# Optimization experiments

Measured on AMD Instinct MI355X. Metric: run time of the kernel, lower is better.

Reference implementation:

```python
"""Hybrid decoder layer with parallel head groups (Hymba-style integration).

One layer (DEPTH = 1) over the residual stream x: (BATCH, SEQ, D_MODEL) float32.
  h   = RMSNorm(x)
  P   = h @ w_in            single combined input projection, columns partitioned into
        [NSA q | NSA k/v for compressed, selected, window branches | NSA branch gates | gMLP u,v]
  A   = native sparse attention head group (16 query heads, 4 KV groups, ALiBi, QK-norm)
  Bm  = chunked gMLP spatial-gating head group (8 channel groups, causal 128x128 mixing per group)
  x   = x + concat(A, Bm) @ w_out
  x   = x + ConvFFN(RMSNorm(x))   gated MLP with causal depthwise conv (width 3) before the activation
Output: (BATCH, SEQ, D_MODEL).
"""
import numpy as np
import jax
import jax.numpy as jnp
from jax import lax

D_MODEL = 2048
BATCH = 4
SEQ = 4096
DEPTH = 1

D_MIX = D_MODEL
NSA_HEADS = 16
NSA_KV_GROUPS = 4
NSA_REP = NSA_HEADS // NSA_KV_GROUPS
HEAD_DIM = 64
NSA_WIDTH = NSA_HEADS * HEAD_DIM
GMLP_WIDTH = D_MIX - NSA_WIDTH
GMLP_GROUPS = 8
GMLP_GROUP_DIM = GMLP_WIDTH // GMLP_GROUPS
GMLP_CHUNK = 128
CMP_BLOCK = 32
CMP_STRIDE = 16
CMP_HIDDEN = 256
SEL_BLOCK = 64
SEL_TOPK = 16
WINDOW = 512
Q_BLOCK = 128
N_BRANCH = 3
Q_COLS = NSA_WIDTH
KV_COLS = NSA_KV_GROUPS * HEAD_DIM
GATE_COLS = NSA_HEADS * N_BRANCH
IN_COLS = Q_COLS + 6 * KV_COLS + GATE_COLS + 2 * GMLP_WIDTH
D_FF = 5632
CONV_WIDTH = 3
NORM_EPS = 1e-6
LN_EPS = 1e-5
NEG_BIG = -1e30
SEL_BIG = 1e9


def _rms_norm(x, w):
    xf = x.astype(jnp.float32)
    y = xf * lax.rsqrt(jnp.mean(xf * xf, axis=-1, keepdims=True) + NORM_EPS)
    return (y * w.astype(jnp.float32)).astype(x.dtype)


def _layer_norm(x, w, b):
    xf = x.astype(jnp.float32)
    mu = jnp.mean(xf, axis=-1, keepdims=True)
    var = jnp.mean(jnp.square(xf - mu), axis=-1, keepdims=True)
    y = (xf - mu) * lax.rsqrt(var + LN_EPS)
    return (y * w.astype(jnp.float32) + b.astype(jnp.float32)).astype(x.dtype)


def _masked_softmax(s, mask):
    s = jnp.where(mask, s, NEG_BIG)
    m = jnp.max(s, axis=-1, keepdims=True)
    e = jnp.where(mask, jnp.exp(s - m), 0.0)
    return e / jnp.maximum(jnp.sum(e, axis=-1, keepdims=True), 1e-30)


def _alibi_slopes(n):
    return np.power(2.0, -8.0 * np.arange(1, n + 1) / n).astype(np.float32)


def _cmp_sel_overlap(n_cmp, n_sel):
    start = np.arange(n_cmp)[:, None] * CMP_STRIDE
    s0 = np.arange(n_sel)[None, :] * SEL_BLOCK
    return ((start < s0 + SEL_BLOCK) & (start + CMP_BLOCK > s0)).astype(np.float32)


def _compress(raw, idx, pos, w1, w2):
    blk = raw[:, idx] + pos[None, None, :, None, :]
    b, n, l, g, d = blk.shape
    blk = blk.transpose(0, 3, 1, 2, 4).reshape(b, g, n, l * d)
    return jax.nn.gelu(blk @ w1) @ w2


def _nsa(q, kc_raw, vc_raw, ks, vs, kw, vw, gate_logits, q_norm_w, k_norm_w, cmp_pos, cmp_w1, cmp_w2):
    B, T, _ = q.shape
    G, R, Dh = NSA_KV_GROUPS, NSA_REP, HEAD_DIM
    n_cmp = (T - CMP_BLOCK) // CMP_STRIDE + 1
    n_sel = T // SEL_BLOCK
    k_sel = min(SEL_TOPK, n_sel)
    n_qb = T // Q_BLOCK

    q = _rms_norm(q.reshape(B, T, NSA_HEADS, Dh), q_norm_w) * (Dh ** -0.5)
    q = q.reshape(B, T, G, R, Dh).transpose(0, 2, 3, 1, 4)
    gates = jax.nn.sigmoid(gate_logits.astype(jnp.float32))
    gates = gates.reshape(B, T, G, R, N_BRANCH).transpose(0, 2, 3, 1, 4)

    def kv_heads(a):
        return a.reshape(B, T, G, Dh)

    idx_c = np.arange(n_cmp)[:, None] * CMP_STRIDE + np.arange(CMP_BLOCK)[None, :]
    kc = _rms_norm(_compress(kv_heads(kc_raw), idx_c, cmp_pos[0], cmp_w1[0], cmp_w2[0]), k_norm_w[0])
    vc = _compress(kv_heads(vc_raw), idx_c, cmp_pos[1], cmp_w1[1], cmp_w2[1])
    cmp_end = jnp.asarray(idx_c[:, -1].astype(np.int32))
    cmp_center = jnp.asarray(idx_c.mean(axis=1).astype(np.float32))
    overlap = jnp.asarray(_cmp_sel_overlap(n_cmp, n_sel))

    ks = _rms_norm(kv_heads(ks), k_norm_w[1]).transpose(0, 2, 1, 3).reshape(B, G, n_sel, SEL_BLOCK, Dh)
    vs = kv_heads(vs).transpose(0, 2, 1, 3).reshape(B, G, n_sel, SEL_BLOCK, Dh)

    pad = ((0, 0), (0, 0), (WINDOW, 0), (0, 0))
    kw = jnp.pad(_rms_norm(kv_heads(kw), k_norm_w[2]).transpose(0, 2, 1, 3), pad)
    vw = jnp.pad(kv_heads(vw).transpose(0, 2, 1, 3), pad)

    slopes = jnp.asarray(_alibi_slopes(NSA_HEADS).reshape(G, R))[None, :, :, None, None]
    b_idx = jnp.arange(B)[:, None, None, None]
    g_idx = jnp.arange(G)[None, :, None, None]
    sel_off = jnp.arange(SEL_BLOCK, dtype=jnp.int32)
    win_off = jnp.arange(WINDOW + Q_BLOCK, dtype=jnp.int32)
    blk_ids = jnp.arange(n_sel, dtype=jnp.int32)

    def attend_block(qb):
        q0 = qb * Q_BLOCK
        qblk = lax.dynamic_slice_in_dim(q, q0, Q_BLOCK, axis=3)
        gblk = lax.dynamic_slice_in_dim(gates, q0, Q_BLOCK, axis=3)
        t = q0 + jnp.arange(Q_BLOCK, dtype=jnp.int32)
        tf = t.astype(jnp.float32)

        s_c = jnp.einsum('bgrqd,bgnd->bgrqn', qblk, kc).astype(jnp.float32)
        s_c = s_c - slopes * (tf[:, None] - cmp_center[None, :])
        p_c = _masked_softmax(s_c, cmp_end[None, :] <= t[:, None])
        o_c = jnp.einsum('bgrqn,bgnd->bgrqd', p_c.astype(vc.dtype), vc)

        imp = jnp.einsum('bgrqn,nj->bgqj', p_c, overlap)
        cur = t[:, None] // SEL_BLOCK
        valid = blk_ids[None, :] <= cur
        forced = (blk_ids[None, :] == 0) | (blk_ids[None, :] == cur) | (blk_ids[None, :] == cur - 1)
        score = jnp.where(valid, jnp.where(forced, SEL_BIG, imp), -SEL_BIG)
        top_val, top_idx = lax.top_k(score, k_sel)
        kg = ks[b_idx, g_idx, top_idx]
        vg = vs[b_idx, g_idx, top_idx]
        pos = top_idx[..., None] * SEL_BLOCK + sel_off
        m_s = (top_val > -0.5 * SEL_BIG)[..., None] & (pos <= t[:, None, None])
        s_s = jnp.einsum('bgrqd,bgqkld->bgrqkl', qblk, kg).astype(jnp.float32)
        s_s = s_s - slopes[..., None] * (tf[:, None, None] - pos.astype(jnp.float32))[:, :, None]
        n_keys = k_sel * SEL_BLOCK
        p_s = _masked_softmax(s_s.reshape(B, G, R, Q_BLOCK, n_keys),
                              m_s.reshape(B, G, 1, Q_BLOCK, n_keys)).reshape(s_s.shape)
        o_s = jnp.einsum('bgrqkl,bgqkld->bgrqd', p_s.astype(vg.dtype), vg)

        kwb = lax.dynamic_slice_in_dim(kw, q0, WINDOW + Q_BLOCK, axis=2)
        vwb = lax.dynamic_slice_in_dim(vw, q0, WINDOW + Q_BLOCK, axis=2)
        posw = q0 - WINDOW + win_off
        dist = t[:, None] - posw[None, :]
        m_w = (posw[None, :] >= 0) & (dist >= 0) & (dist < WINDOW)
        s_w = jnp.einsum('bgrqd,bgkd->bgrqk', qblk, kwb).astype(jnp.float32)
        s_w = s_w - slopes * dist.astype(jnp.float32)
        p_w = _masked_softmax(s_w, m_w)
        o_w = jnp.einsum('bgrqk,bgkd->bgrqd', p_w.astype(vwb.dtype), vwb)

        o = gblk[..., 0:1] * o_c + gblk[..., 1:2] * o_s + gblk[..., 2:3] * o_w
        return o.astype(q.dtype)

    out = lax.map(attend_block, jnp.arange(n_qb, dtype=jnp.int32))
    return out.transpose(1, 0, 4, 2, 3, 5).reshape(B, T, NSA_WIDTH)


def _spatial_gating(z, ln_w, ln_b, sw, sb):
    B, T, _ = z.shape
    u, v = jnp.split(jax.nn.gelu(z), 2, axis=-1)
    v = _layer_norm(v, ln_w, ln_b)
    v = v.reshape(B, T // GMLP_CHUNK, GMLP_CHUNK, GMLP_GROUPS, GMLP_GROUP_DIM)
    causal = jnp.tril(jnp.ones((GMLP_CHUNK, GMLP_CHUNK), dtype=bool))
    w = jnp.where(causal[None], sw, jnp.zeros_like(sw))
    v_mix = jnp.einsum('gts,bnsgc->bntgc', w, v) + sb.T[None, None, :, :, None]
    return u * v_mix.reshape(B, T, GMLP_WIDTH)


def _conv_ffn(x, w_up, conv_w, conv_b, w_down):
    h = x @ w_up
    T = h.shape[1]
    hp = jnp.pad(h, ((0, 0), (CONV_WIDTH - 1, 0), (0, 0)))
    h = conv_b + sum(conv_w[k] * hp[:, k:k + T] for k in range(CONV_WIDTH))
    gate, up = jnp.split(h, 2, axis=-1)
    return (jax.nn.silu(gate) * up) @ w_down


def setup_inputs(seed: int = 0) -> dict:
    key = jax.random.key(seed)
    ks = jax.random.split(key, 18)
    f32 = jnp.float32
    nrm = lambda k, shape, s: jax.random.normal(k, shape, f32) * s
    return {
        "x": nrm(ks[0], (BATCH, SEQ, D_MODEL), 1.0),
        "attn_norm_w": 1.0 + nrm(ks[1], (D_MODEL,), 0.02),
        "w_in": nrm(ks[2], (D_MODEL, IN_COLS), D_MODEL ** -0.5),
        "q_norm_w": 1.0 + nrm(ks[3], (HEAD_DIM,), 0.02),
        "k_norm_w": 1.0 + nrm(ks[4], (N_BRANCH, HEAD_DIM), 0.02),
        "cmp_pos": nrm(ks[5], (2, CMP_BLOCK, HEAD_DIM), 0.1),
        "cmp_w1": nrm(ks[6], (2, CMP_BLOCK * HEAD_DIM, CMP_HIDDEN), (CMP_BLOCK * HEAD_DIM) ** -0.5),
        "cmp_w2": nrm(ks[7], (2, CMP_HIDDEN, HEAD_DIM), CMP_HIDDEN ** -0.5),
        "gmlp_ln_w": 1.0 + nrm(ks[8], (GMLP_WIDTH,), 0.02),
        "gmlp_ln_b": nrm(ks[9], (GMLP_WIDTH,), 0.02),
        "spatial_w": nrm(ks[10], (GMLP_GROUPS, GMLP_CHUNK, GMLP_CHUNK), 0.5 * GMLP_CHUNK ** -0.5),
        "spatial_b": 1.0 + nrm(ks[11], (GMLP_GROUPS, GMLP_CHUNK), 0.1),
        "w_out": nrm(ks[12], (D_MIX, D_MODEL), D_MIX ** -0.5),
        "ffn_norm_w": 1.0 + nrm(ks[13], (D_MODEL,), 0.02),
        "w_up": nrm(ks[14], (D_MODEL, 2 * D_FF), D_MODEL ** -0.5),
        "conv_w": nrm(ks[15], (CONV_WIDTH, 2 * D_FF), CONV_WIDTH ** -0.5),
        "conv_b": nrm(ks[16], (2 * D_FF,), 0.02),
        "w_down": nrm(ks[17], (D_FF, D_MODEL), D_FF ** -0.5),
    }


def reference(x, attn_norm_w, w_in, q_norm_w, k_norm_w, cmp_pos, cmp_w1, cmp_w2, gmlp_ln_w, gmlp_ln_b,
              spatial_w, spatial_b, w_out, ffn_norm_w, w_up, conv_w, conv_b, w_down):
    splits = [int(c) for c in np.cumsum([Q_COLS] + [KV_COLS] * 6 + [GATE_COLS])]
    for _ in range(DEPTH):
        h = _rms_norm(x, attn_norm_w)
        proj = h @ w_in
        q, kc, vc, ksl, vsl, kwn, vwn, gl, z = jnp.split(proj, splits, axis=-1)
        a = _nsa(q, kc, vc, ksl, vsl, kwn, vwn, gl, q_norm_w, k_norm_w, cmp_pos, cmp_w1, cmp_w2)
        b = _spatial_gating(z, gmlp_ln_w, gmlp_ln_b, spatial_w, spatial_b)
        x = x + jnp.concatenate([a, b], axis=-1) @ w_out
        x = x + _conv_ffn(_rms_norm(x, ffn_norm_w), w_up, conv_w, conv_b, w_down)
    return x
```

## Files before the change

kernel.hip:

```cpp
#include <hip/hip_runtime.h>
#include <cstdio>
#include <cstdint>

constexpr int D_MODEL = 2048, BATCH = 4, SEQ = 4096, MTOK = BATCH * SEQ;
constexpr int IN_COLS = 4656, NPROJ = 4864;
constexpr int D_FF = 5632, N_UP = 2 * D_FF;
constexpr int NBG = 16;
constexpr size_t KVSZ = (size_t)NBG * SEQ * 64;
constexpr float LOG2E = 1.4426950408889634f;

constexpr size_t MiB = 1u << 20;
constexpr size_t WS_CTL = 0;
constexpr size_t WS_WIN = 1 * MiB, WS_WOUT = 20 * MiB, WS_WUP = 28 * MiB, WS_WDOWN = 72 * MiB, WS_W1C = 94 * MiB;
constexpr size_t WS_SMALL = 96 * MiB;
constexpr size_t SM_BIASP = 0, SM_BIAS1 = 65536, SM_R2 = 131072, SM_W2T = 196608  , SM_SWB = 262144  ;
constexpr size_t WS_XN = 97 * MiB;
constexpr size_t WS_Q = 161 * MiB;
constexpr size_t WS_KV6 = 193 * MiB;
constexpr size_t WS_U = 241 * MiB, WS_GV = 273 * MiB;
constexpr size_t WS_GATES = 305 * MiB;
constexpr size_t WS_VSTAT = 308 * MiB;
constexpr size_t WS_KC = 310 * MiB, WS_VC = 310 * MiB + 524288;
constexpr size_t WS_HC = 311 * MiB;
constexpr size_t WS_AB = 315 * MiB;
// ... 145 lines not shown
    static constexpr bool PERM = true, AFTER_DRAIN = false;
    bf16_t* HC; const float* bias1;
    __device__ __forceinline__ void operator()(const f32x4 (&acc)[2][2][4][2], const Unit& u, int wr, int wc, int fr, int fq) const {
        const int row0 = u.pm * BM + wr * 64 + fr, col0 = wc * 32 + 8 * fq;
        f32x4 bv[2][2];
#pragma unroll
        for (int bj = 0; bj < 2; ++bj)
#pragma unroll
            for (int n = 0; n < 2; ++n) bv[bj][n] = *(const f32x4*)(bias1 + u.pn * 256 + col0 + bj * HALF + 4 * n);
#pragma unroll
        for (int ai = 0; ai < 2; ++ai)
#pragma unroll
            for (int m = 0; m < 4; ++m) { bf16_t* rowp = HC + (size_t)(row0 + ai * HALF + m * 16) * 256 + col0;
#pragma unroll
                for (int bj = 0; bj < 2; ++bj) { f32x4 v0 = acc[ai][bj][m][0] + bv[bj][0], v1 = acc[ai][bj][m][1] + bv[bj][1];
#pragma unroll
                    for (int e = 0; e < 4; ++e) { v0[e] = gelu_tanh(v0[e]); v1[e] = gelu_tanh(v1[e]); }
                    u32x4 o; o.x = cvt_pk_bf16(v0[0], v0[1]); o.y = cvt_pk_bf16(v0[2], v0[3]); o.z = cvt_pk_bf16(v1[0], v1[1]); o.w = cvt_pk_bf16(v1[2], v1[3]);
                    *(u32x4*)(rowp + bj * HALF) = o; } }
    }
};
struct CmpOrder {
    int c, G;
    __device__ bool next(int i, Unit& u) const { const int L = i * G + c; if (L >= 32) return false; u.pm = L; u.pn = L >> 4; return true; }
    __device__ __forceinline__ void a_ready(const Unit&) const {}
    __device__ __forceinline__ void done(const Unit&) const {}
};
struct EpiRes1 {
    static constexpr bool PERM = false, AFTER_DRAIN = false;
    const float* x; float* out; bf16_t* X1b; float* SSQ;
    __device__ __forceinline__ void operator()(const f32x4 (&acc)[2][2][4][2], const Unit& u, int wr, int wc, int fr, int fq) const {
        const int row0 = u.pm * BM + wr * 64 + fr, col0 = u.pn * BM + wc * 32 + 4 * fq;
#pragma unroll
        for (int ai = 0; ai < 2; ++ai)
#pragma unroll
            for (int mp = 0; mp < 2; ++mp) {
                f32x4 xin[2][2][2];
#pragma unroll
                for (int mi = 0; mi < 2; ++mi)
#pragma unroll
                    for (int bj = 0; bj < 2; ++bj)
#pragma unroll
                        for (int n = 0; n < 2; ++n) xin[mi][bj][n] = *(const f32x4*)(x + (size_t)(row0 + ai * HALF + (2 * mp + mi) * 16) * D_MODEL + col0 + bj * HALF + n * 16);
                __builtin_amdgcn_sched_barrier(0);
#pragma unroll
                for (int mi = 0; mi < 2; ++mi) { const int m = 2 * mp + mi, row = row0 + ai * HALF + m * 16; const size_t off = (size_t)row * D_MODEL + col0; float ss = 0.f;
#pragma unroll
                    for (int bj = 0; bj < 2; ++bj)
#pragma unroll
                        for (int n = 0; n < 2; ++n) { const f32x4 v = xin[mi][bj][n] + acc[ai][bj][m][n];
                            ss += (v[0] * v[0] + v[1] * v[1]) + (v[2] * v[2] + v[3] * v[3]);
                            u32x2_t w; w.x = cvt_pk_bf16(v[0], v[1]); w.y = cvt_pk_bf16(v[2], v[3]); *(u32x2_t*)(X1b + off + bj * HALF + n * 16) = w; }
                    ss += __shfl_xor(ss, 16); ss += __shfl_xor(ss, 32);
                    if (fq == 0) SSQ[(size_t)row * 32 + u.pn * 4 + wc] = ss; }
                __builtin_amdgcn_sched_barrier(0);
            }
    }
};
struct EpiUpV1 {
    static constexpr bool PERM = true, AFTER_DRAIN = false;
    bf16_t* HID; const float* R2;
    __device__ __forceinline__ void operator()(const f32x4 (&acc)[2][2][4][2], const Unit& u, int wr, int wc, int fr, int fq) const {
        const int row0 = u.pm * BM + wr * 64 + fr, col0 = u.pn * BM + wc * 32 + 8 * fq;
#pragma unroll
        for (int ai = 0; ai < 2; ++ai)
#pragma unroll
            for (int m = 0; m < 4; ++m) { const int row = row0 + ai * HALF + m * 16; const float r = R2[row]; bf16_t* rowp = HID + (size_t)row * N_UP + col0;
#pragma unroll
                for (int bj = 0; bj < 2; ++bj) { const f32x4 v0 = acc[ai][bj][m][0] * r, v1 = acc[ai][bj][m][1] * r;
                    u32x4 o; o.x = cvt_pk_bf16(v0[0], v0[1]); o.y = cvt_pk_bf16(v0[2], v0[3]); o.z = cvt_pk_bf16(v1[0], v1[1]); o.w = cvt_pk_bf16(v1[2], v1[3]);
                    *(u32x4*)(rowp + bj * HALF) = o; } }
    }
};
struct EpiDown {
    static constexpr bool PERM = false, AFTER_DRAIN = false;
    float* out; const bf16_t* X1b;
    __device__ __forceinline__ void operator()(const f32x4 (&acc)[2][2][4][2], const Unit& u, int wr, int wc, int fr, int fq) const {
        const int row0 = u.pm * BM + wr * 64 + fr, col0 = u.pn * BM + wc * 32 + 4 * fq;
#pragma unroll
        for (int ai = 0; ai < 2; ++ai) {
            u32x2_t xin[4][2][2];
#pragma unroll
            for (int m = 0; m < 4; ++m)
#pragma unroll
                for (int bj = 0; bj < 2; ++bj)
#pragma unroll
                    for (int n = 0; n < 2; ++n) xin[m][bj][n] = *(const u32x2_t*)(X1b + (size_t)(row0 + ai * HALF + m * 16) * D_MODEL + col0 + bj * HALF + n * 16);
            __builtin_amdgcn_sched_barrier(0);
#pragma unroll
// ... 348 lines not shown
}

__device__ __forceinline__ void conv_item(const Ptrs& P, int b, int idx) {
    const int t = idx / 704, c8 = idx % 704, c0 = 8 * c8, j = c0 >> 7, i0 = c0 & 127;
    const bf16_t* HID = (const bf16_t*)(P.ws + WS_HID); const float* cw = P.in[15]; const float* cb = P.in[16];
    float gt[8], up[8];
#pragma unroll
    for (int e = 0; e < 8; ++e) { gt[e] = cb[c0 + e]; up[e] = cb[D_FF + c0 + e]; }
#pragma unroll
    for (int k = 0; k < 3; ++k) { const int tt = t - 2 + k; if (tt < 0) continue;
        float hg[8], hu[8]; unpack8(*(const u32x4_t*)(HID + (size_t)tt * N_UP + 256 * j + i0), hg); unpack8(*(const u32x4_t*)(HID + (size_t)tt * N_UP + 256 * j + 128 + i0), hu);
#pragma unroll
        for (int e = 0; e < 8; ++e) { gt[e] += cw[(size_t)k * N_UP + c0 + e] * hg[e]; up[e] += cw[(size_t)k * N_UP + D_FF + c0 + e] * hu[e]; } }
    float r[8];
#pragma unroll
    for (int e = 0; e < 8; ++e) r[e] = gt[e] * sigmoidf_(gt[e]) * up[e];
    u32x4_t o; o.x = pk2(r[0], r[1]); o.y = pk2(r[2], r[3]); o.z = pk2(r[4], r[5]); o.w = pk2(r[6], r[7]);
    *(u32x4_t*)((bf16_t*)(P.ws + WS_G) + ((size_t)b * SEQ + t) * D_FF + c0) = o;
}

constexpr int LW_CH = 32;
constexpr int LW_OUT = 32 * 64, LW_UP = 32 * 352, LW_DOWN = 88 * 64, LW_C_OUT = LW_OUT / LW_CH, LW_C_UP = LW_UP / LW_CH, LW_C_DOWN = LW_DOWN / LW_CH, LW_CHUNKS = LW_C_OUT + LW_C_UP + LW_C_DOWN;
static_assert(LW_OUT % LW_CH == 0 && LW_UP % LW_CH == 0 && LW_DOWN % LW_CH == 0, "late weight items per chunk");
template <class RowMap>
__device__ __forceinline__ void lw_load(float (&v)[32], const float* __restrict__ W, int N, int item, int lane) {
    const int nblk = N / 32, kb = item / nblk, nb = item % nblk;
    const float* p = W + (size_t)(64 * kb + (lane >> 5)) * N + 32 * nb + (lane & 31);
#pragma unroll
    for (int i = 0; i < 32; ++i) v[i] = p[(size_t)(2 * i) * N];
}
template <class RowMap>
__device__ __forceinline__ void lw_store(const float (&v)[32], int K, int N, bf16_t* WT, const float* __restrict__ kscale, RowMap rm, LAS float* scr, int item, int lane) {
    const int nblk = N / 32, kb = item / nblk, nb = item % nblk, k0 = 64 * kb, n0 = 32 * nb;
#pragma unroll
    for (int i = 0; i < 32; ++i) { const int kk = 2 * i + (lane >> 5); scr[kk * 33 + (lane & 31)] = kscale ? v[i] * kscale[k0 + kk] : v[i]; }
    asm volatile("s_waitcnt lgkmcnt(0)" ::: "memory");
    const int c = lane & 7;
#pragma unroll
    for (int j = 0; j < 4; ++j) { const int nl = (lane >> 3) + 8 * j; const LAS float* s = scr + (8 * c) * 33 + nl;
        u32x4_t o; o.x = pk2(s[0 * 33], s[1 * 33]); o.y = pk2(s[2 * 33], s[3 * 33]); o.z = pk2(s[4 * 33], s[5 * 33]); o.w = pk2(s[6 * 33], s[7 * 33]);
        *(u32x4_t*)(WT + (size_t)rm(n0 + nl) * K + k0 + 8 * c) = o; }
    asm volatile("s_waitcnt lgkmcnt(0)" ::: "memory");
}
template <class RowMap>
__device__ __forceinline__ void lw_run(const float* __restrict__ W, int K, int N, bf16_t* WT, const float* __restrict__ kscale, RowMap rm, LAS float* scr, int item0, int wave, int lane) {
    float va[32], vb[32];
    lw_load<RowMap>(va, W, N, item0 + wave, lane);
    lw_load<RowMap>(vb, W, N, item0 + wave + 8, lane);  lw_store(va, K, N, WT, kscale, rm, scr, item0 + wave, lane);
    lw_load<RowMap>(va, W, N, item0 + wave + 16, lane); lw_store(vb, K, N, WT, kscale, rm, scr, item0 + wave + 8, lane);
    lw_load<RowMap>(vb, W, N, item0 + wave + 24, lane); lw_store(va, K, N, WT, kscale, rm, scr, item0 + wave + 16, lane);
    lw_store(vb, K, N, WT, kscale, rm, scr, item0 + wave + 24, lane);
}
__device__ __forceinline__ void late_weight_chunk(const Ptrs& P, LAS unsigned char* lds, int chunk, const int wave) {
    const int lane = fresh_lane();
    LAS float* scr = (LAS float*)(lds + wave * 16384);
    unsigned char* ws = P.ws;
    if (chunk < LW_C_UP) lw_run(P.in[14], 2048, N_UP, (bf16_t*)(ws + WS_WUP), P.in[13], RmWup(), scr, chunk * LW_CH, wave, lane);
    else if (chunk < LW_C_UP + LW_C_DOWN) lw_run(P.in[17], D_FF, 2048, (bf16_t*)(ws + WS_WDOWN), nullptr, RmIdent(), scr, (chunk - LW_C_UP) * LW_CH, wave, lane);
    else lw_run(P.in[12], 2048, 2048, (bf16_t*)(ws + WS_WOUT), nullptr, RmIdent(), scr, (chunk - LW_C_UP - LW_C_DOWN) * LW_CH, wave, lane);
}

namespace nsa {
using bf16x8 = __attribute__((ext_vector_type(8))) short;
using s16x4 = __attribute__((ext_vector_type(4))) short;
using f32x16 = __attribute__((ext_vector_type(16))) float;
typedef float f32x2_t __attribute__((ext_vector_type(2))); typedef __bf16 bf16x2_t __attribute__((ext_vector_type(2)));
constexpr int L_K = 0, L_V = 16384, L_WSF = 32768, L_OST = 34816, L_IMP = 100352, L_MASK = 116736, L_WU = 117248, L_END = 117312;
constexpr int SLOTB = 8192;
constexpr float THR = 8.0f;
#define NSA_SBAR() __builtin_amdgcn_sched_barrier(0)
__device__ __forceinline__ int crow(int r, int hi) { return (r & 3) + 8 * (r >> 2) + 4 * hi; }
__device__ __forceinline__ void glds16(const void* gbase  , unsigned voff  , unsigned lds_dst) { unsigned keep;
    asm volatile("s_mov_b32 %0, m0\n\ts_mov_b32 m0, %3\n\ts_nop 0\n\tglobal_load_lds_dwordx4 %1, %2\n\ts_mov_b32 m0, %0" : "=&s"(keep) : "v"(voff), "s"(gbase), "s"(lds_dst) : "memory"); }
// ... 286 lines not shown
            const int qt = 63 - (k >> 4), g = 3 - ((k >> 2) & 3), b = k & 3;
            nxt = nsa_unit(P, lds, b * 4 + g, qt, wave_s, qctr, G);
        } else {
            nxt = 0;
            if (wave_s == 0 && fresh_lane() == 0) nxt = G + (int)__hip_atomic_fetch_add(qctr, 1u, __ATOMIC_RELAXED, __HIP_MEMORY_SCOPE_AGENT);
            late_weight_chunk(P, lds, k - 1024, wave_s);
        }
        if (wave_s == 0 && fresh_lane() == 0) *qs = nxt;
        NSA_WAIT_BAR();
        k = __builtin_amdgcn_readfirstlane(*qs);
    }
}
}

namespace p2 {
using nsa::bf16x8; using nsa::f32x16; using nsa::s16x4; using nsa::crow; using nsa::glds16; using nsa::cvtpk_s;
#define P2_WAIT_BAR() asm volatile("s_waitcnt vmcnt(0) lgkmcnt(0)\n\ts_barrier" ::: "memory")
constexpr int CB_BUF = 40960;
constexpr int CP_STRIDE = 65;
__device__ __forceinline__ void compress_unit(const Ptrs& P, LAS unsigned char* lds, int u, const int wave_s) {
    unsigned char* ws = P.ws;
    const int lane = fresh_lane(), r32 = lane & 31, hi = lane >> 5, wid = wave_s;
    const int kv = u >> 6, bg = (u >> 2) & 15, n0 = 64 * (u & 3);
    const bf16_t* Ag = (const bf16_t*)(ws + WS_KV6) + (size_t)kv * KVSZ + (size_t)bg * SEQ * 64 + (size_t)n0 * 1024;
    const bf16_t* Bg = (const bf16_t*)(ws + WS_W1C) + (size_t)kv * 256 * 2048;
    const unsigned lds0 = (unsigned)(uintptr_t)lds;
    const unsigned aoff = (unsigned)(lane * 1024 + wid * 8) * 2u, boff = (unsigned)(lane * 2048 + wid * 8) * 2u;
    const unsigned dstw = lds0 + wid * 1024;
#define P2_DMA_TILE(kt, buf) do { const unsigned d_ = (unsigned)__builtin_amdgcn_readfirstlane(dstw + (buf) * CB_BUF); \
        glds16(Ag + (kt) * 64, aoff, d_); \
        _Pragma("unroll") for (int ct_ = 0; ct_ < 4; ++ct_) glds16(Bg + (size_t)ct_ * 64 * 2048 + (kt) * 64, boff, d_ + 8192u * (ct_ + 1)); } while (0)
    const int ct = wid >> 1, half = wid & 1, ncol0 = 64 * ct + 32 * half;
    f32x16 hT[2]; hT[0] = f32x16{}; hT[1] = f32x16{};
    P2_DMA_TILE(0, 0); P2_WAIT_BAR();
    for (int kt = 0; kt < 32; ++kt) {
        const int buf = kt & 1;
        if (kt + 1 < 32) P2_DMA_TILE(kt + 1, buf ^ 1);
        LAS const char* sa = (LAS const char*)(lds + buf * CB_BUF) + hi * 1024 + r32 * 16;
        LAS const char* sb = (LAS const char*)(lds + buf * CB_BUF + 8192 * (ct + 1)) + half * 512 + hi * 1024 + r32 * 16;
#pragma unroll
        for (int d0 = 0; d0 < 4; ++d0) {
            const bf16x8 bf = *(LAS const bf16x8*)(sb + d0 * 2048), a0 = *(LAS const bf16x8*)(sa + d0 * 2048), a1 = *(LAS const bf16x8*)(sa + d0 * 2048 + 512);
            hT[0] = __builtin_amdgcn_mfma_f32_32x32x16_bf16(bf, a0, hT[0], 0, 0, 0);
            hT[1] = __builtin_amdgcn_mfma_f32_32x32x16_bf16(bf, a1, hT[1], 0, 0, 0);
        }
        P2_WAIT_BAR();
    }
    const float* bias1 = (const float*)(ws + WS_SMALL + SM_BIAS1) + kv * 256 + ncol0;
    bf16x8 hb[2][2];
#pragma unroll
    for (int mt = 0; mt < 2; ++mt) {
        float g[16];
#pragma unroll
        for (int r = 0; r < 16; ++r) g[r] = gelu_tanh(hT[mt][r] + bias1[crow(r, hi)]);
#pragma unroll
        for (int s = 0; s < 2; ++s) { u32x4_t w; w.x = cvtpk_s(g[8 * s], g[8 * s + 1]); w.y = cvtpk_s(g[8 * s + 2], g[8 * s + 3]); w.z = cvtpk_s(g[8 * s + 4], g[8 * s + 5]); w.w = cvtpk_s(g[8 * s + 6], g[8 * s + 7]);
            hb[mt][s] = __builtin_bit_cast(bf16x8, w); }
    }
    const bf16_t* w2t = (const bf16_t*)(ws + WS_SMALL + SM_W2T) + (size_t)kv * 64 * 256;
    f32x16 oT[2][2];
#pragma unroll
    for (int dt = 0; dt < 2; ++dt)
#pragma unroll
        for (int mt = 0; mt < 2; ++mt) oT[dt][mt] = f32x16{};
#pragma unroll
    for (int dt = 0; dt < 2; ++dt)
#pragma unroll
        for (int s = 0; s < 2; ++s) {
            const bf16_t* wp = w2t + (size_t)(32 * dt + r32) * 256 + ncol0 + 16 * s + 4 * hi;
            const u32x2_t lo = *(const u32x2_t*)wp, hi2 = *(const u32x2_t*)(wp + 8);
            const u32x4_t wv = {lo.x, lo.y, hi2.x, hi2.y}; const bf16x8 wf = __builtin_bit_cast(bf16x8, wv);
#pragma unroll
            for (int mt = 0; mt < 2; ++mt) oT[dt][mt] = __builtin_amdgcn_mfma_f32_32x32x16_bf16(wf, hb[mt][s], oT[dt][mt], 0, 0, 0);
        }
    LAS float* part = (LAS float*)lds + wid * 64 * CP_STRIDE;
#pragma unroll
    for (int dt = 0; dt < 2; ++dt)
#pragma unroll
        for (int mt = 0; mt < 2; ++mt)
#pragma unroll
            for (int r = 0; r < 16; ++r) part[(32 * mt + r32) * CP_STRIDE + 32 * dt + crow(r, hi)] = oT[dt][mt][r];
    P2_WAIT_BAR();
    {
        const int tid = wid * 64 + lane, m = tid >> 3, dg = tid & 7;
        float o[8];
#pragma unroll
        for (int e = 0; e < 8; ++e) { float s = 0.f;
#pragma unroll
            for (int w = 0; w < 8; ++w) s += ((LAS const float*)lds)[(w * 64 + m) * CP_STRIDE + 8 * dg + e];
            o[e] = s; }
        if (kv == 0) {
            float ss = 0.f;
#pragma unroll
            for (int e = 0; e < 8; ++e) ss += o[e] * o[e];
            ss += __shfl_xor(ss, 1); ss += __shfl_xor(ss, 2); ss += __shfl_xor(ss, 4);
            const float rr = __builtin_amdgcn_rsqf(ss * (1.0f / 64.0f) + 1e-6f);
#pragma unroll
            for (int e = 0; e < 8; ++e) o[e] *= rr * P.in[4][8 * dg + e];
        }
        const int n = n0 + m;
        u32x4_t v = {0u, 0u, 0u, 0u};
        if (n < 255) { v.x = cvtpk_s(o[0], o[1]); v.y = cvtpk_s(o[2], o[3]); v.z = cvtpk_s(o[4], o[5]); v.w = cvtpk_s(o[6], o[7]); }
        *(u32x4_t*)((bf16_t*)(ws + (kv ? WS_VC : WS_KC)) + ((size_t)bg * 256 + n) * 64 + 8 * dg) = v;
    }
    P2_WAIT_BAR();
#undef P2_DMA_TILE
}

constexpr int G_V = 0, G_ST = 32768, G_OST = 33792, G_END = 33792 + 65536;
__device__ __forceinline__ void gmlp_unit(const Ptrs& P, LAS unsigned char* lds, int unit, const int wave_s) {
    unsigned char* ws = P.ws;
    const int lane = fresh_lane(), r32 = lane & 31, hi = lane >> 5, wid = wave_s, tid = wid * 64 + lane;
    const int g = unit & 7, chunk = (unit >> 3) & 31, b = unit >> 8; const int m0 = b * SEQ + chunk * 128;
    const bf16_t* GV = (const bf16_t*)(ws + WS_GV); const bf16_t* U = (const bf16_t*)(ws + WS_U); const float* VSTAT = (const float*)(ws + WS_VSTAT);
    const bf16_t* SWB = (const bf16_t*)(ws + WS_SMALL + SM_SWB) + (size_t)g * 16384;
    bf16_t* AB = (bf16_t*)(ws + WS_AB);
    const float* ln_w = P.in[8]; const float* ln_b = P.in[9]; const float* sbp = P.in[11];
    LAS float* st = (LAS float*)(lds + G_ST);
    if (tid < 128) { const float* p = VSTAT + (size_t)(m0 + tid) * 32; float s1 = 0.f, s2 = 0.f;
#pragma unroll
        for (int i = 0; i < 16; ++i) { s1 += p[2 * i]; s2 += p[2 * i + 1]; }
        const float mean = s1 * (1.0f / 1024.0f); float var = s2 * (1.0f / 1024.0f) - mean * mean; var = var < 0.f ? 0.f : var;
        st[2 * tid] = mean; st[2 * tid + 1] = __builtin_amdgcn_rsqf(var + 1e-5f); }
    P2_WAIT_BAR();
#pragma unroll
    for (int i = 0; i < 4; ++i) { const int idx = tid + 512 * i, s = idx >> 4, c8 = idx & 15;
        const u32x4_t raw = *(const u32x4_t*)(GV + (size_t)(m0 + s) * 1024 + g * 128 + 8 * c8); float f[8]; unpack8(raw, f);
        const float mean = st[2 * s], rstd = st[2 * s + 1];
        const f32x4_t w0 = *(const f32x4_t*)(ln_w + g * 128 + 8 * c8), w1 = *(const f32x4_t*)(ln_w + g * 128 + 8 * c8 + 4), b0 = *(const f32x4_t*)(ln_b + g * 128 + 8 * c8), b1 = *(const f32x4_t*)(ln_b + g * 128 + 8 * c8 + 4);
        float y[8];
#pragma unroll
        for (int e = 0; e < 4; ++e) { y[e] = (f[e] - mean) * rstd * w0[e] + b0[e]; y[4 + e] = (f[4 + e] - mean) * rstd * w1[e] + b1[e]; }
        u32x4_t o; o.x = cvtpk_s(y[0], y[1]); o.y = cvtpk_s(y[2], y[3]); o.z = cvtpk_s(y[4], y[5]); o.w = cvtpk_s(y[6], y[7]);
        const int st_ = s >> 6, sk = s & 63, ch = c8 >> 3, x = c8 & 7;
        *(LAS u32x4_t*)(lds + G_V + (st_ * 2 + ch) * 8192 + (x >> 2) * 4096 + (sk >> 4) * 1024 + (sk & 15) * 64 + (x & 3) * 16) = o; }
    P2_WAIT_BAR();
    const int tb = wid >> 1, ch = wid & 1;
    f32x16 o[2]; o[0] = f32x16{}; o[1] = f32x16{};
    const int vb0 = (int)((unsigned)(uintptr_t)lds + G_V) + ((lane >> 4) & 1) * 32 + (lane & 3) * 8 + (4 * hi + ((lane & 15) >> 2)) * 64;
    const int nst = tb >= 2 ? 2 : 1;
    for (int st_ = 0; st_ < nst; ++st_) {
        bf16x8 pa[4];
#pragma unroll
        for (int ks = 0; ks < 4; ++ks) {
            const bf16_t* wp = SWB + (size_t)(32 * tb + r32) * 128 + 64 * st_ + 16 * ks + 4 * hi;
            const u32x2_t lo = *(const u32x2_t*)wp, hi2 = *(const u32x2_t*)(wp + 8);
            const u32x4_t wv = {lo.x, lo.y, hi2.x, hi2.y}; pa[ks] = __builtin_bit_cast(bf16x8, wv); }
        nsa::pv(o, vb0 + (st_ * 2 + ch) * 8192, pa[0], pa[1], pa[2], pa[3]);
    }
    LAS float* ostg = (LAS float*)(lds + G_OST) + wid * 2048;
#pragma unroll
    for (int r = 0; r < 16; ++r) { const int orow = crow(r, hi);
#pragma unroll
        for (int d0 = 0; d0 < 2; ++d0) ostg[orow * 64 + d0 * 32 + r32] = o[d0][r]; }
    asm volatile("s_waitcnt lgkmcnt(0)" ::: "memory");
#pragma unroll
    for (int i = 0; i < 4; ++i) { const int row = i * 8 + (lane >> 3), c8 = lane & 7, t = 32 * tb + row;
        const f32x4_t v0 = *(LAS const f32x4_t*)(ostg + row * 64 + c8 * 8), v1 = *(LAS const f32x4_t*)(ostg + row * 64 + c8 * 8 + 4);
        const size_t grow = (size_t)(m0 + t); const int col = g * 128 + 64 * ch + 8 * c8;
        float uf[8]; unpack8(*(const u32x4_t*)(U + grow * 1024 + col), uf);
        const float sbv = sbp[g * 128 + t];
        u32x4_t w; w.x = cvtpk_s(uf[0] * (v0[0] + sbv), uf[1] * (v0[1] + sbv)); w.y = cvtpk_s(uf[2] * (v0[2] + sbv), uf[3] * (v0[3] + sbv));
        w.z = cvtpk_s(uf[4] * (v1[0] + sbv), uf[5] * (v1[1] + sbv)); w.w = cvtpk_s(uf[6] * (v1[2] + sbv), uf[7] * (v1[3] + sbv));
        *(u32x4_t*)(AB + grow * 2048 + 1024 + col) = w; }
    P2_WAIT_BAR();
}
#undef P2_WAIT_BAR
}

#define XB_TMO      128
#define XB_XCNT(j)  (256  + 64 * (j))
#define XB_XSUB(j)  (1280 + 64 * (j))
#define XB_XGEN(j)  (2304 + 64 * (j))
#define XB_TOP      3328
#define XB_TOPGEN   3392
#define XCD_BAR_WORDS 3456
#define XB_SPIN_CAP (1u << 18)

__device__ __forceinline__ unsigned xb_ld(unsigned* p)              { return __hip_atomic_load(p, __ATOMIC_RELAXED, __HIP_MEMORY_SCOPE_AGENT); }
__device__ __forceinline__ unsigned xb_add(unsigned* p, unsigned v) { return __hip_atomic_fetch_add(p, v, __ATOMIC_RELAXED, __HIP_MEMORY_SCOPE_AGENT); }
__device__ __forceinline__ unsigned xb_xcc_id() { return (unsigned)__builtin_amdgcn_s_getreg((3 << 11) | 20) & 0xFu; }
#define XB_SPIN(cond, bar) do { unsigned _sp = 0; while (cond) { __builtin_amdgcn_s_sleep(1); \
    if ((++_sp & 255u) == 0u) { if (xb_ld(&(bar)[XB_TMO])) break; if (_sp > XB_SPIN_CAP) { atomicAdd(&(bar)[XB_TMO], 1u); break; } } } } while (0)

struct XcdBarrier {
    unsigned* bar; unsigned x; unsigned w0;
    volatile LAS unsigned* st;
};

__device__ __forceinline__ XcdBarrier xcd_barrier_post(unsigned* bar, volatile LAS unsigned* st, int wave_s) {
    XcdBarrier b; b.bar = bar; b.x = xb_xcc_id(); b.st = st; b.w0 = wave_s == 0 ? 1u : 0u;
    if (b.w0 && fresh_lane() == 0) (void)xb_add(&bar[XB_XCNT(b.x)], 1u);
    return b;
}
__device__ __forceinline__ void xcd_barrier_complete(unsigned* bar, unsigned x, unsigned& nloc, unsigned& nx) {
    const unsigned G = gridDim.x * gridDim.y * gridDim.z;
    unsigned sum, cnt, mine, sp = 0u;
    for (;;) {
// ... 29 lines not shown
            asm volatile("s_waitcnt vmcnt(0)" ::: "memory");
        } else {
            XB_SPIN(xb_ld(&bar[XB_XGEN(b.x)]) == gen, bar);
            __builtin_amdgcn_fence(__ATOMIC_ACQUIRE, "agent");
            asm volatile("s_waitcnt vmcnt(0)" ::: "memory");
        }
    }
    __syncthreads();
}

constexpr int LDS_BYTES = 147456;
constexpr int LDS_XCH = 132096;
constexpr int LDS_MISC = 145408;
__global__ void __launch_bounds__(512, 2) mega_fwd(Ptrs P) {
    extern __shared__ __attribute__((aligned(16))) unsigned char lds_raw[];
    LAS unsigned char* lds = (LAS unsigned char*)lds_raw;
    unsigned char* ws = P.ws;
    const int wave = __builtin_amdgcn_readfirstlane(threadIdx.x >> 6);
    const int G = gridDim.x, bid = blockIdx.x;
    if (wave == 0) { const int l_ = fresh_lane(); if (l_ < 2) ((LAS unsigned*)(lds + LDS_MISC))[l_] = 0u; }
    __syncthreads();
    const XcdBarrier bar = xcd_barrier_post((unsigned*)(ws + WS_CTL), (volatile LAS unsigned*)(lds + LDS_MISC), wave);
    p0_prologue(P, lds, bid, G, wave);
    xcd_barrier(bar);
    if (bid == 0) bias1_stage(ws, fresh_tid(wave));
    {
        pg8::Gemm g{(const bf16_t*)(ws + WS_XN), (const bf16_t*)(ws + WS_WIN), MTOK, NPROJ, 2048, 2048};
        pg8::StaticOrder S; S.init(MTOK, NPROJ, G, bid);
        pg8::EpiProj E{(bf16_t*)(ws + WS_Q), (bf16_t*)(ws + WS_KV6), (bf16_t*)(ws + WS_U), (bf16_t*)(ws + WS_GV), (float*)(ws + WS_GATES), (float*)(ws + WS_VSTAT), P.in[3], P.in[4]};
        pg8::gemm_phase<pg8::EpiProj, pg8::StaticOrder, true, true>(lds, g, S, E, wave);
    }
    xcd_barrier(bar);
    if (bid < 128 && G >= 256) p2::compress_unit(P, lds, bid, wave);
    else if (G >= 256) { for (int u = bid - 128; u < 1024; u += G - 128) p2::gmlp_unit(P, lds, u, wave); }
    xcd_barrier(bar);
    nsa::nsa_phase(P, lds, bid, G, wave);
    xcd_barrier(bar);
    {
        pg8::Gemm g{(const bf16_t*)(ws + WS_AB), (const bf16_t*)(ws + WS_WOUT), MTOK, 2048, 2048, 2048};
        pg8::StaticOrder S; S.init(MTOK, 2048, G, bid);
        pg8::EpiRes1 E{P.in[0], P.out, (bf16_t*)(ws + WS_XN), (float*)(ws + WS_SSQ)};
        pg8::gemm_phase<pg8::EpiRes1, pg8::StaticOrder, true, true>(lds, g, S, E, wave);
    }
    xcd_barrier(bar);
    for (int m = bid * 512 + fresh_tid(wave); m < MTOK; m += G * 512) {
        const float* p = (const float*)(ws + WS_SSQ) + (size_t)m * 32; float s = 0.f;
#pragma unroll
        for (int i = 0; i < 32; ++i) s += p[i];
        ((float*)(ws + WS_SMALL + SM_R2))[m] = __builtin_amdgcn_rsqf(s * (1.0f / D_MODEL) + 1e-6f);
    }
    xcd_barrier(bar);
    {
        pg8::Gemm g{(const bf16_t*)(ws + WS_XN), (const bf16_t*)(ws + WS_WUP), MTOK, N_UP, 2048, 2048};
        pg8::StaticOrder S; S.init(MTOK, N_UP, G, bid);
        pg8::EpiUpConv E{(bf16_t*)(ws + WS_G), (const float*)(ws + WS_SMALL + SM_R2), P.in[15], P.in[16], (float*)(ws + WS_HLAST), (float*)(ws + WS_FIRST), lds + LDS_XCH};
        pg8::gemm_phase<pg8::EpiUpConv, pg8::StaticOrder, true, true>(lds, g, S, E, wave);
    }
    xcd_barrier(bar);
    for (int it = bid * 512 + fresh_tid(wave); it < 60 * 44 * 2 * 16; it += G * 512) {
        const int c8 = it & 15, row = (it >> 4) & 1, tl_ = it >> 5, pn = tl_ % 44, pmi = tl_ / 44, pm = pmi + pmi / 15 + 1;
        const float* cw = P.in[15]; const float* cb = P.in[16]; (void)cb;
        const float* fp = (const float*)(ws + WS_FIRST) + ((size_t)(pm * 44 + pn) * 2 + row) * 256 + 8 * c8;
        const float* lp = (const float*)(ws + WS_HLAST) + ((size_t)((pm - 1) * 44 + pn) * 2) * 256 + 8 * c8;
        const int ch = pn * 128 + 8 * c8;
        float r[8];
#pragma unroll
        for (int e = 0; e < 8; ++e) {
// ... 37 lines not shown
```

Baseline: 1.740 ms.

## Prefetch next gMLP unit inputs, triple-buffer compress DMA, hoist per-unit constants

The gMLP phase becomes a double-buffered loop. Each block loads the next unit's GV/U/bias inputs into registers while computing the current one. The spatial weights and LayerNorm params are hoisted out of the loop, on the assumption that a block's group stays constant (stride G-128 must be a multiple of 8). The compress GEMM moves from double to triple buffering with partial vmcnt waits, the residual epilogue issues all x loads per half at once, and the late-weight transpose applies its k-scale after the LDS transpose using vector loads. The cost is higher register pressure and a correctness dependence on the group-invariance assumption.

```diff
diff --git a/kernel.hip b/kernel.hip
--- a/kernel.hip
+++ b/kernel.hip
@@ -201,29 +201,27 @@
     __device__ __forceinline__ void operator()(const f32x4 (&acc)[2][2][4][2], const Unit& u, int wr, int wc, int fr, int fq) const {
         const int row0 = u.pm * BM + wr * 64 + fr, col0 = u.pn * BM + wc * 32 + 4 * fq;
 #pragma unroll
-        for (int ai = 0; ai < 2; ++ai)
-#pragma unroll
-            for (int mp = 0; mp < 2; ++mp) {
-                f32x4 xin[2][2][2];
-#pragma unroll
-                for (int mi = 0; mi < 2; ++mi)
-#pragma unroll
-                    for (int bj = 0; bj < 2; ++bj)
-#pragma unroll
-                        for (int n = 0; n < 2; ++n) xin[mi][bj][n] = *(const f32x4*)(x + (size_t)(row0 + ai * HALF + (2 * mp + mi) * 16) * D_MODEL + col0 + bj * HALF + n * 16);
-                __builtin_amdgcn_sched_barrier(0);
-#pragma unroll
-                for (int mi = 0; mi < 2; ++mi) { const int m = 2 * mp + mi, row = row0 + ai * HALF + m * 16; const size_t off = (size_t)row * D_MODEL + col0; float ss = 0.f;
-#pragma unroll
-                    for (int bj = 0; bj < 2; ++bj)
-#pragma unroll
-                        for (int n = 0; n < 2; ++n) { const f32x4 v = xin[mi][bj][n] + acc[ai][bj][m][n];
-                            ss += (v[0] * v[0] + v[1] * v[1]) + (v[2] * v[2] + v[3] * v[3]);
-                            u32x2_t w; w.x = cvt_pk_bf16(v[0], v[1]); w.y = cvt_pk_bf16(v[2], v[3]); *(u32x2_t*)(X1b + off + bj * HALF + n * 16) = w; }
-                    ss += __shfl_xor(ss, 16); ss += __shfl_xor(ss, 32);
-                    if (fq == 0) SSQ[(size_t)row * 32 + u.pn * 4 + wc] = ss; }
-                __builtin_amdgcn_sched_barrier(0);
-            }
+        for (int ai = 0; ai < 2; ++ai) {
+            f32x4 xin[4][2][2];
+#pragma unroll
+            for (int m = 0; m < 4; ++m)
+#pragma unroll
+                for (int bj = 0; bj < 2; ++bj)
+#pragma unroll
+                    for (int n = 0; n < 2; ++n) xin[m][bj][n] = *(const f32x4*)(x + (size_t)(row0 + ai * HALF + m * 16) * D_MODEL + col0 + bj * HALF + n * 16);
+            __builtin_amdgcn_sched_barrier(0);
+#pragma unroll
+            for (int m = 0; m < 4; ++m) { const int row = row0 + ai * HALF + m * 16; const size_t off = (size_t)row * D_MODEL + col0; float ss = 0.f;
+#pragma unroll
+                for (int bj = 0; bj < 2; ++bj)
+#pragma unroll
+                    for (int n = 0; n < 2; ++n) { const f32x4 v = xin[m][bj][n] + acc[ai][bj][m][n];
+                        ss += (v[0] * v[0] + v[1] * v[1]) + (v[2] * v[2] + v[3] * v[3]);
+                        u32x2_t w; w.x = cvt_pk_bf16(v[0], v[1]); w.y = cvt_pk_bf16(v[2], v[3]); *(u32x2_t*)(X1b + off + bj * HALF + n * 16) = w; }
+                ss += __shfl_xor(ss, 16); ss += __shfl_xor(ss, 32);
+                if (fq == 0) SSQ[(size_t)row * 32 + u.pn * 4 + wc] = ss; }
+            __builtin_amdgcn_sched_barrier(0);
+        }
     }
 };
 struct EpiUpV1 {
@@ -638,13 +636,15 @@
 template <class RowMap>
 __device__ __forceinline__ void lw_store(const float (&v)[32], int K, int N, bf16_t* WT, const float* __restrict__ kscale, RowMap rm, LAS float* scr, int item, int lane) {
     const int nblk = N / 32, kb = item / nblk, nb = item % nblk, k0 = 64 * kb, n0 = 32 * nb;
-#pragma unroll
-    for (int i = 0; i < 32; ++i) { const int kk = 2 * i + (lane >> 5); scr[kk * 33 + (lane & 31)] = kscale ? v[i] * kscale[k0 + kk] : v[i]; }
+    const int c = lane & 7;
+    f32x4_t sc0 = {1.f, 1.f, 1.f, 1.f}, sc1 = sc0;
+    if (kscale) { sc0 = *(const f32x4_t*)(kscale + k0 + 8 * c); sc1 = *(const f32x4_t*)(kscale + k0 + 8 * c + 4); }
+#pragma unroll
+    for (int i = 0; i < 32; ++i) scr[(2 * i + (lane >> 5)) * 33 + (lane & 31)] = v[i];
     asm volatile("s_waitcnt lgkmcnt(0)" ::: "memory");
-    const int c = lane & 7;
 #pragma unroll
     for (int j = 0; j < 4; ++j) { const int nl = (lane >> 3) + 8 * j; const LAS float* s = scr + (8 * c) * 33 + nl;
-        u32x4_t o; o.x = pk2(s[0 * 33], s[1 * 33]); o.y = pk2(s[2 * 33], s[3 * 33]); o.z = pk2(s[4 * 33], s[5 * 33]); o.w = pk2(s[6 * 33], s[7 * 33]);
+        u32x4_t o; o.x = pk2(s[0 * 33] * sc0[0], s[1 * 33] * sc0[1]); o.y = pk2(s[2 * 33] * sc0[2], s[3 * 33] * sc0[3]); o.z = pk2(s[4 * 33] * sc1[0], s[5 * 33] * sc1[1]); o.w = pk2(s[6 * 33] * sc1[2], s[7 * 33] * sc1[3]);
         *(u32x4_t*)(WT + (size_t)rm(n0 + nl) * K + k0 + 8 * c) = o; }
     asm volatile("s_waitcnt lgkmcnt(0)" ::: "memory");
 }
@@ -997,10 +997,11 @@
         _Pragma("unroll") for (int ct_ = 0; ct_ < 4; ++ct_) glds16(Bg + (size_t)ct_ * 64 * 2048 + (kt) * 64, boff, d_ + 8192u * (ct_ + 1)); } while (0)
     const int ct = wid >> 1, half = wid & 1, ncol0 = 64 * ct + 32 * half;
     f32x16 hT[2]; hT[0] = f32x16{}; hT[1] = f32x16{};
-    P2_DMA_TILE(0, 0); P2_WAIT_BAR();
+    P2_DMA_TILE(0, 0); P2_DMA_TILE(1, 1);
+    asm volatile("s_waitcnt vmcnt(5) lgkmcnt(0)\n\ts_barrier" ::: "memory");
     for (int kt = 0; kt < 32; ++kt) {
-        const int buf = kt & 1;
-        if (kt + 1 < 32) P2_DMA_TILE(kt + 1, buf ^ 1);
+        const int buf = kt % 3;
+        if (kt + 2 < 32) P2_DMA_TILE(kt + 2, (kt + 2) % 3);
         LAS const char* sa = (LAS const char*)(lds + buf * CB_BUF) + hi * 1024 + r32 * 16;
         LAS const char* sb = (LAS const char*)(lds + buf * CB_BUF + 8192 * (ct + 1)) + half * 512 + hi * 1024 + r32 * 16;
 #pragma unroll
@@ -1009,7 +1010,8 @@
             hT[0] = __builtin_amdgcn_mfma_f32_32x32x16_bf16(bf, a0, hT[0], 0, 0, 0);
             hT[1] = __builtin_amdgcn_mfma_f32_32x32x16_bf16(bf, a1, hT[1], 0, 0, 0);
         }
-        P2_WAIT_BAR();
+        if (kt + 2 < 32) asm volatile("s_waitcnt vmcnt(5) lgkmcnt(0)\n\ts_barrier" ::: "memory");
+        else asm volatile("s_waitcnt vmcnt(0) lgkmcnt(0)\n\ts_barrier" ::: "memory");
     }
     const float* bias1 = (const float*)(ws + WS_SMALL + SM_BIAS1) + kv * 256 + ncol0;
     bf16x8 hb[2][2];
@@ -1073,62 +1075,93 @@
 }
 
 constexpr int G_V = 0, G_ST = 32768, G_OST = 33792, G_END = 33792 + 65536;
-__device__ __forceinline__ void gmlp_unit(const Ptrs& P, LAS unsigned char* lds, int unit, const int wave_s) {
+struct GmlpIn { u32x4_t raw[4]; u32x4_t uraw[4]; float sbv[4]; };
+__device__ __forceinline__ void gmlp_load(GmlpIn& in, const Ptrs& P, int unit, int tid, int lane, int r32, int hi, int wid) {
     unsigned char* ws = P.ws;
-    const int lane = fresh_lane(), r32 = lane & 31, hi = lane >> 5, wid = wave_s, tid = wid * 64 + lane;
     const int g = unit & 7, chunk = (unit >> 3) & 31, b = unit >> 8; const int m0 = b * SEQ + chunk * 128;
-    const bf16_t* GV = (const bf16_t*)(ws + WS_GV); const bf16_t* U = (const bf16_t*)(ws + WS_U); const float* VSTAT = (const float*)(ws + WS_VSTAT);
-    const bf16_t* SWB = (const bf16_t*)(ws + WS_SMALL + SM_SWB) + (size_t)g * 16384;
+    const bf16_t* GV = (const bf16_t*)(ws + WS_GV); const bf16_t* U = (const bf16_t*)(ws + WS_U);
+    const int tb = wid >> 1, ch = wid & 1; (void)r32; (void)hi;
+#pragma unroll
+    for (int i = 0; i < 4; ++i) { const int idx = tid + 512 * i, s = idx >> 4, c8 = idx & 15; in.raw[i] = *(const u32x4_t*)(GV + (size_t)(m0 + s) * 1024 + g * 128 + 8 * c8); }
+#pragma unroll
+    for (int i = 0; i < 4; ++i) { const int row = i * 8 + (lane >> 3), t = 32 * tb + row; in.uraw[i] = *(const u32x4_t*)(U + (size_t)(m0 + t) * 1024 + g * 128 + 64 * ch + 8 * (lane & 7)); in.sbv[i] = P.in[11][g * 128 + t]; }
+}
+__device__ __forceinline__ void gmlp_compute(const GmlpIn& in, const f32x4_t (&sv)[8], const bf16x8 (&pa)[2][4], const f32x4_t w0, const f32x4_t w1, const f32x4_t b0, const f32x4_t b1, const Ptrs& P, LAS unsigned char* lds, int unit, int tid, int lane, int r32, int hi, int wid) {
+    unsigned char* ws = P.ws;
+    const int g = unit & 7, chunk = (unit >> 3) & 31, b = unit >> 8; const int m0 = b * SEQ + chunk * 128;
     bf16_t* AB = (bf16_t*)(ws + WS_AB);
-    const float* ln_w = P.in[8]; const float* ln_b = P.in[9]; const float* sbp = P.in[11];
     LAS float* st = (LAS float*)(lds + G_ST);
-    if (tid < 128) { const float* p = VSTAT + (size_t)(m0 + tid) * 32; float s1 = 0.f, s2 = 0.f;
-#pragma unroll
-        for (int i = 0; i < 16; ++i) { s1 += p[2 * i]; s2 += p[2 * i + 1]; }
+    const int tb = wid >> 1, ch = wid & 1;
+    if (tid < 128) { float s1 = 0.f, s2 = 0.f;
+#pragma unroll
+        for (int i = 0; i < 8; ++i) { s1 += sv[i][0] + sv[i][2]; s2 += sv[i][1] + sv[i][3]; }
         const float mean = s1 * (1.0f / 1024.0f); float var = s2 * (1.0f / 1024.0f) - mean * mean; var = var < 0.f ? 0.f : var;
         st[2 * tid] = mean; st[2 * tid + 1] = __builtin_amdgcn_rsqf(var + 1e-5f); }
-    P2_WAIT_BAR();
+    asm volatile("s_waitcnt lgkmcnt(0)\n\ts_barrier" ::: "memory");
 #pragma unroll
     for (int i = 0; i < 4; ++i) { const int idx = tid + 512 * i, s = idx >> 4, c8 = idx & 15;
-        const u32x4_t raw = *(const u32x4_t*)(GV + (size_t)(m0 + s) * 1024 + g * 128 + 8 * c8); float f[8]; unpack8(raw, f);
+        float f[8]; unpack8(in.raw[i], f);
         const float mean = st[2 * s], rstd = st[2 * s + 1];
-        const f32x4_t w0 = *(const f32x4_t*)(ln_w + g * 128 + 8 * c8), w1 = *(const f32x4_t*)(ln_w + g * 128 + 8 * c8 + 4), b0 = *(const f32x4_t*)(ln_b + g * 128 + 8 * c8), b1 = *(const f32x4_t*)(ln_b + g * 128 + 8 * c8 + 4);
         float y[8];
 #pragma unroll
         for (int e = 0; e < 4; ++e) { y[e] = (f[e] - mean) * rstd * w0[e] + b0[e]; y[4 + e] = (f[4 + e] - mean) * rstd * w1[e] + b1[e]; }
         u32x4_t o; o.x = cvtpk_s(y[0], y[1]); o.y = cvtpk_s(y[2], y[3]); o.z = cvtpk_s(y[4], y[5]); o.w = cvtpk_s(y[6], y[7]);
-        const int st_ = s >> 6, sk = s & 63, ch = c8 >> 3, x = c8 & 7;
-        *(LAS u32x4_t*)(lds + G_V + (st_ * 2 + ch) * 8192 + (x >> 2) * 4096 + (sk >> 4) * 1024 + (sk & 15) * 64 + (x & 3) * 16) = o; }
-    P2_WAIT_BAR();
-    const int tb = wid >> 1, ch = wid & 1;
+        const int st_ = s >> 6, sk = s & 63, chh = c8 >> 3, x = c8 & 7;
+        *(LAS u32x4_t*)(lds + G_V + (st_ * 2 + chh) * 8192 + (x >> 2) * 4096 + (sk >> 4) * 1024 + (sk & 15) * 64 + (x & 3) * 16) = o; }
+    asm volatile("s_waitcnt lgkmcnt(0)\n\ts_barrier" ::: "memory");
     f32x16 o[2]; o[0] = f32x16{}; o[1] = f32x16{};
     const int vb0 = (int)((unsigned)(uintptr_t)lds + G_V) + ((lane >> 4) & 1) * 32 + (lane & 3) * 8 + (4 * hi + ((lane & 15) >> 2)) * 64;
-    const int nst = tb >= 2 ? 2 : 1;
-    for (int st_ = 0; st_ < nst; ++st_) {
-        bf16x8 pa[4];
+    nsa::pv(o, vb0 + ch * 8192, pa[0][0], pa[0][1], pa[0][2], pa[0][3]);
+    if (tb >= 2) nsa::pv(o, vb0 + (2 + ch) * 8192, pa[1][0], pa[1][1], pa[1][2], pa[1][3]);
+    LAS float* ostg = (LAS float*)(lds + G_OST) + wid * 2048;
+#pragma unroll
+    for (int r = 0; r < 16; ++r) { const int orow = crow(r, hi);
+#pragma unroll
+        for (int d0 = 0; d0 < 2; ++d0) ostg[orow * 64 + d0 * 32 + r32] = o[d0][r]; }
+    asm volatile("s_waitcnt lgkmcnt(0)" ::: "memory");
+#pragma unroll
+    for (int i = 0; i < 4; ++i) { const int row = i * 8 + (lane >> 3), c8 = lane & 7, t = 32 * tb + row;
+        const f32x4_t v0 = *(LAS const f32x4_t*)(ostg + row * 64 + c8 * 8), v1 = *(LAS const f32x4_t*)(ostg + row * 64 + c8 * 8 + 4);
+        const size_t grow = (size_t)(m0 + t); const int col = g * 128 + 64 * ch + 8 * c8;
+        float uf[8]; unpack8(in.uraw[i], uf);
+        const float sb_ = in.sbv[i];
+        u32x4_t w; w.x = cvtpk_s(uf[0] * (v0[0] + sb_), uf[1] * (v0[1] + sb_)); w.y = cvtpk_s(uf[2] * (v0[2] + sb_), uf[3] * (v0[3] + sb_));
+        w.z = cvtpk_s(uf[4] * (v1[0] + sb_), uf[5] * (v1[1] + sb_)); w.w = cvtpk_s(uf[6] * (v1[2] + sb_), uf[7] * (v1[3] + sb_));
+        *(u32x4_t*)(AB + grow * 2048 + 1024 + col) = w; }
+    asm volatile("s_waitcnt lgkmcnt(0)\n\ts_barrier" ::: "memory");
+}
+__device__ __forceinline__ void gmlp_run(const Ptrs& P, LAS unsigned char* lds, int u0, int stride, int nunits, const int wave_s) {
+    const int lane = fresh_lane(), r32 = lane & 31, hi = lane >> 5, wid = wave_s, tid = wid * 64 + lane;
+    GmlpIn A, B;
+    int u = u0;
+    bf16x8 pa[2][4];
+    { const bf16_t* SWB = (const bf16_t*)(P.ws + WS_SMALL + SM_SWB) + (size_t)(u0 & 7) * 16384; const int tb = wid >> 1;
+#pragma unroll
+      for (int st_ = 0; st_ < 2; ++st_)
 #pragma unroll
         for (int ks = 0; ks < 4; ++ks) {
             const bf16_t* wp = SWB + (size_t)(32 * tb + r32) * 128 + 64 * st_ + 16 * ks + 4 * hi;
             const u32x2_t lo = *(const u32x2_t*)wp, hi2 = *(const u32x2_t*)(wp + 8);
-            const u32x4_t wv = {lo.x, lo.y, hi2.x, hi2.y}; pa[ks] = __builtin_bit_cast(bf16x8, wv); }
-        nsa::pv(o, vb0 + (st_ * 2 + ch) * 8192, pa[0], pa[1], pa[2], pa[3]);
-    }
-    LAS float* ostg = (LAS float*)(lds + G_OST) + wid * 2048;
-#pragma unroll
-    for (int r = 0; r < 16; ++r) { const int orow = crow(r, hi);
-#pragma unroll
-        for (int d0 = 0; d0 < 2; ++d0) ostg[orow * 64 + d0 * 32 + r32] = o[d0][r]; }
-    asm volatile("s_waitcnt lgkmcnt(0)" ::: "memory");
-#pragma unroll
-    for (int i = 0; i < 4; ++i) { const int row = i * 8 + (lane >> 3), c8 = lane & 7, t = 32 * tb + row;
-        const f32x4_t v0 = *(LAS const f32x4_t*)(ostg + row * 64 + c8 * 8), v1 = *(LAS const f32x4_t*)(ostg + row * 64 + c8 * 8 + 4);
-        const size_t grow = (size_t)(m0 + t); const int col = g * 128 + 64 * ch + 8 * c8;
-        float uf[8]; unpack8(*(const u32x4_t*)(U + grow * 1024 + col), uf);
-        const float sbv = sbp[g * 128 + t];
-        u32x4_t w; w.x = cvtpk_s(uf[0] * (v0[0] + sbv), uf[1] * (v0[1] + sbv)); w.y = cvtpk_s(uf[2] * (v0[2] + sbv), uf[3] * (v0[3] + sbv));
-        w.z = cvtpk_s(uf[4] * (v1[0] + sbv), uf[5] * (v1[1] + sbv)); w.w = cvtpk_s(uf[6] * (v1[2] + sbv), uf[7] * (v1[3] + sbv));
-        *(u32x4_t*)(AB + grow * 2048 + 1024 + col) = w; }
-    P2_WAIT_BAR();
+            const u32x4_t wv = {lo.x, lo.y, hi2.x, hi2.y}; pa[st_][ks] = __builtin_bit_cast(bf16x8, wv); } }
+    const int c8v = tid & 15, g0 = u0 & 7;
+    const f32x4_t w0 = *(const f32x4_t*)(P.in[8] + g0 * 128 + 8 * c8v), w1 = *(const f32x4_t*)(P.in[8] + g0 * 128 + 8 * c8v + 4), b0 = *(const f32x4_t*)(P.in[9] + g0 * 128 + 8 * c8v), b1 = *(const f32x4_t*)(P.in[9] + g0 * 128 + 8 * c8v + 4);
+    const float* VSTAT = (const float*)(P.ws + WS_VSTAT);
+#define GMLP_STATS(sv_, unit_) do { const int m0_ = ((unit_) >> 8) * SEQ + (((unit_) >> 3) & 31) * 128; const f32x4_t* p_ = (const f32x4_t*)(VSTAT + (size_t)(m0_ + (tid & 127)) * 32); \
+        _Pragma("unroll") for (int i_ = 0; i_ < 8; ++i_) sv_[i_] = p_[i_]; } while (0)
+    f32x4_t sv[8];
+    if (u < nunits) gmlp_load(A, P, u, tid, lane, r32, hi, wid);
+    while (u < nunits) {
+        GMLP_STATS(sv, u);
+        if (u + stride < nunits) gmlp_load(B, P, u + stride, tid, lane, r32, hi, wid);
+        gmlp_compute(A, sv, pa, w0, w1, b0, b1, P, lds, u, tid, lane, r32, hi, wid);
+        u += stride; if (u >= nunits) break;
+        GMLP_STATS(sv, u);
+        if (u + stride < nunits) gmlp_load(A, P, u + stride, tid, lane, r32, hi, wid);
+        gmlp_compute(B, sv, pa, w0, w1, b0, b1, P, lds, u, tid, lane, r32, hi, wid);
+        u += stride;
+    }
+#undef GMLP_STATS
+    asm volatile("s_waitcnt vmcnt(0) lgkmcnt(0)\n\ts_barrier" ::: "memory");
 }
 #undef P2_WAIT_BAR
 }
@@ -1224,7 +1257,7 @@
     }
     xcd_barrier(bar);
     if (bid < 128 && G >= 256) p2::compress_unit(P, lds, bid, wave);
-    else if (G >= 256) { for (int u = bid - 128; u < 1024; u += G - 128) p2::gmlp_unit(P, lds, u, wave); }
+    else if (G >= 256) p2::gmlp_run(P, lds, bid - 128, G - 128, 1024, wave);
     xcd_barrier(bar);
     nsa::nsa_phase(P, lds, bid, G, wave);
     xcd_barrier(bar);
```

Measured after the change: 1.733 ms. About the same (-0.4%).
